# Performance work log

Measured on AMD Instinct MI355X. Metric: run time of the kernel, lower is better.

Reference implementation:

```python
import functools
import jax, jax.numpy as jnp
from jax import lax

D_MODEL = 1024
BATCH = 32
SEQ = 256
DEPTH = 1
DEC_BATCH = 8
DEC_SEQ = 1024
PAST_LEN = 256

GRID_W = 64
N_HEADS = 8
N_KV_HEADS = 2
HEAD_DIM = 64
GROUP = N_HEADS // N_KV_HEADS
ATTN_W = N_HEADS * HEAD_DIM
KV_W = N_KV_HEADS * HEAD_DIM
WINDOW = 128
ATTN_SCALE = HEAD_DIM ** -0.5
ROPE_BASE = 10000.0
ROPE_PAIRS_AXIS = HEAD_DIM // 4
D_RNN = 512
N_RNN_BLOCKS = 8
RNN_BLOCK = D_RNN // N_RNN_BLOCKS
CONV_W = 4
CONV_LEFT = 2
RG_C = 8.0
D_MIX = ATTN_W + D_RNN
D_IN = ATTN_W + 2 * KV_W + 2 * D_RNN
N_MOD = 6
PEER_HEADS = 8
N_KEYS = 128
N_EXPERTS = N_KEYS * N_KEYS
PEER_DQ = 256
PEER_TOPK = 16
PEER_BLOCK = 128
EPS = 1e-6


def rms_norm(x, g):
    xf = x.astype(jnp.float32)
    y = xf * lax.rsqrt(jnp.mean(xf * xf, axis=-1, keepdims=True) + EPS)
    return (y * g.astype(jnp.float32)).astype(x.dtype)


def modulated_norm(x, g, shift, scale):
    return rms_norm(x, g) * (1 + scale) + shift


def adaln_mods(cvec, w_mod, b_mod):
    m = jnp.einsum('...d,de->...e', jax.nn.silu(cvec), w_mod) + b_mod
    return jnp.split(m, N_MOD, axis=-1)


def centred_dwconv(x, conv_w, conv_b):
    S = x.shape[1]
    xp = jnp.pad(x, ((0, 0), (CONV_LEFT, CONV_W - 1 - CONV_LEFT), (0, 0)))
    y = conv_b
    for j in range(CONV_W):
        y = y + xp[:, j:j + S] * conv_w[j]
    return y


def mixer_inputs(h, w_in, conv_w, conv_b):
    B, S = h.shape[:2]
    p = jnp.einsum('bsd,dp->bsp', h, w_in)
    q, k, v, xr, yg = jnp.split(p, [ATTN_W, ATTN_W + KV_W, ATTN_W + 2 * KV_W, ATTN_W + 2 * KV_W + D_RNN], axis=-1)
    q = q.reshape(B, S, N_HEADS, HEAD_DIM)
    k = k.reshape(B, S, N_KV_HEADS, HEAD_DIM)
    v = v.reshape(B, S, N_KV_HEADS, HEAD_DIM)
    xr = centred_dwconv(xr, conv_w, conv_b)
    return q, k, v, xr, yg


def block_diag(x, w):
    xb = x.reshape(x.shape[:-1] + (N_RNN_BLOCKS, RNN_BLOCK))
    return jnp.einsum('bsnc,ncd->bsnd', xb, w).reshape(x.shape)


def _lin_combine(left, right):
    a1, b1 = left
    a2, b2 = right
    return (a1 * a2, a2 * b1 + b2)


def rglru_direction(xr, w_a, b_a, w_i, b_i, lam, h0, reverse):
    xf = xr.astype(jnp.float32)
    r = jax.nn.sigmoid(block_diag(xf, w_a) + b_a)
    gi = jax.nn.sigmoid(block_diag(xf, w_i) + b_i)
    log_a = -RG_C * r * jax.nn.softplus(-lam.astype(jnp.float32))
    a = jnp.exp(log_a)
    b = jnp.sqrt(-jnp.expm1(2.0 * log_a)) * gi * xf
    a_cum, b_cum = lax.associative_scan(_lin_combine, (a, b), reverse=reverse, axis=1)
    return a_cum * h0[:, None, :].astype(jnp.float32) + b_cum


def rglru_mixer(xr, yg, rg_w_a, rg_b_a, rg_w_i, rg_b_i, rg_lambda, h0_f, h0_b):
    hf = rglru_direction(xr, rg_w_a[0], rg_b_a[0], rg_w_i[0], rg_b_i[0], rg_lambda[0], h0_f, False)
    hb = rglru_direction(xr, rg_w_a[1], rg_b_a[1], rg_w_i[1], rg_b_i[1], rg_lambda[1], h0_b, True)
    o = ((hf + hb) * jax.nn.gelu(yg.astype(jnp.float32))).astype(xr.dtype)
    return o, hf[:, -1], hb[:, 0]


def axial_rope(rows):
    row = jnp.repeat(jnp.arange(rows, dtype=jnp.float32), GRID_W)
    col = jnp.tile(jnp.arange(GRID_W, dtype=jnp.float32), rows)
    inv = ROPE_BASE ** (-jnp.arange(ROPE_PAIRS_AXIS, dtype=jnp.float32) / ROPE_PAIRS_AXIS)
    ang = jnp.concatenate([row[:, None] * inv, col[:, None] * inv], axis=-1)
    return jnp.cos(ang), jnp.sin(ang)


def apply_rope(x, cos, sin):
    xf = x.astype(jnp.float32)
    c = cos[None, :, None, :]
    s = sin[None, :, None, :]
    x1, x2 = xf[..., :HEAD_DIM // 2], xf[..., HEAD_DIM // 2:]
    return jnp.concatenate([x1 * c - x2 * s, x2 * c + x1 * s], axis=-1).astype(x.dtype)


def context_attention(q, k, v, sink):
    B, S = q.shape[:2]
    qg = q.reshape(B, S, N_KV_HEADS, GROUP, HEAD_DIM)
    s = jnp.einsum('bqkgd,bckd->bkgqc', qg, k).astype(jnp.float32) * ATTN_SCALE
    sk = jnp.broadcast_to(sink.astype(jnp.float32).reshape(1, N_KV_HEADS, GROUP, 1, 1), s.shape[:-1] + (1,))
    p = jax.nn.softmax(jnp.concatenate([s, sk], axis=-1), axis=-1)[..., :-1]
    o = jnp.einsum('bkgqc,bckd->bqkgd', p.astype(v.dtype), v)
    return o.reshape(B, S, ATTN_W)


def band_blocks(t, nb):
    B = t.shape[0]
    tp = jnp.pad(t, ((0, 0), (WINDOW, WINDOW), (0, 0), (0, 0))).reshape(B, nb + 2, WINDOW, N_KV_HEADS, HEAD_DIM)
    return jnp.concatenate([tp[:, :-2], tp[:, 1:-1], tp[:, 2:]], axis=2)


def latent_attention(q, k, v, sink, *, cos, sin, k_ctx, v_ctx):
    B, S = q.shape[:2]
    nb = S // WINDOW
    q = apply_rope(q, cos, sin)
    k = apply_rope(k, cos, sin)
    qb = q.reshape(B, nb, WINDOW, N_KV_HEADS, GROUP, HEAD_DIM)
    k_band = band_blocks(k, nb)
    v_band = band_blocks(v, nb)
    s_band = jnp.einsum('bnqkgd,bnckd->bkgnqc', qb, k_band).astype(jnp.float32) * ATTN_SCALE
    s_ctx = jnp.einsum('bnqkgd,bckd->bkgnqc', qb, k_ctx).astype(jnp.float32) * ATTN_SCALE
    blk = jnp.arange(nb)[:, None, None]
    qpos = blk * WINDOW + jnp.arange(WINDOW)[None, :, None]
    kpos = (blk - 1) * WINDOW + jnp.arange(3 * WINDOW)[None, None, :]
    mask = (jnp.abs(qpos - kpos) <= WINDOW) & (kpos >= 0) & (kpos < S)
    s_band = jnp.where(mask, s_band, -jnp.inf)
    sk = jnp.broadcast_to(sink.astype(jnp.float32).reshape(1, N_KV_HEADS, GROUP, 1, 1, 1), s_ctx.shape[:-1] + (1,))
    p = jax.nn.softmax(jnp.concatenate([s_band, s_ctx, sk], axis=-1), axis=-1)
    n_band = 3 * WINDOW
    n_ctx = k_ctx.shape[1]
    p_band = p[..., :n_band].astype(v.dtype)
    p_ctx = p[..., n_band:n_band + n_ctx].astype(v.dtype)
    o = (jnp.einsum('bkgnqc,bnckd->bnqkgd', p_band, v_band)
         + jnp.einsum('bkgnqc,bckd->bnqkgd', p_ctx, v_ctx))
    return o.reshape(B, S, ATTN_W)


def peer(h, w_query, sub_keys, u_tab, v_tab):
    B, S, D = h.shape
    xt = h.reshape((B * S) // PEER_BLOCK, PEER_BLOCK, D)

    def retrieve(xb):
        q = jnp.einsum('td,dhq->thq', xb, w_query)
        q1, q2 = jnp.split(q, 2, axis=-1)
        s1 = jnp.einsum('thq,hkq->thk', q1, sub_keys[:, 0]).astype(jnp.float32)
        s2 = jnp.einsum('thq,hkq->thk', q2, sub_keys[:, 1]).astype(jnp.float32)
        v1, i1 = lax.top_k(s1, PEER_TOPK)
        v2, i2 = lax.top_k(s2, PEER_TOPK)
        cand = (v1[..., :, None] + v2[..., None, :]).reshape(PEER_BLOCK, PEER_HEADS, PEER_TOPK * PEER_TOPK)
        cid = (i1[..., :, None] * N_KEYS + i2[..., None, :]).reshape(PEER_BLOCK, PEER_HEADS, PEER_TOPK * PEER_TOPK)
        best, pos = lax.top_k(cand, PEER_TOPK)
        eid = jnp.take_along_axis(cid, pos, axis=-1)
        g = jax.nn.softmax(best, axis=-1)
        u = jnp.take(u_tab, eid, axis=0)
        act = jax.nn.gelu(jnp.einsum('td,thkd->thk', xb, u).astype(jnp.float32))
        vv = jnp.take(v_tab, eid, axis=0)
        return jnp.einsum('thk,thkd->td', (g * act).astype(vv.dtype), vv)

    return lax.map(retrieve, xt).reshape(B, S, D)


def trunk_layer(x, mods, lw, attend, h0_f, h0_b):
    (g_mix, g_ffn, w_in, conv_w, conv_b, rg_w_a, rg_b_a, rg_w_i, rg_b_i, rg_lambda,
     attn_sink, w_out, pq, psk, pu, pv) = lw
    sh1, sc1, ga1, sh2, sc2, ga2 = mods
    h = modulated_norm(x, g_mix, sh1, sc1)
    q, k, v, xr, yg = mixer_inputs(h, w_in, conv_w, conv_b)
    o_att = attend(q, k, v, attn_sink)
    o_rnn, hf, hb = rglru_mixer(xr, yg, rg_w_a, rg_b_a, rg_w_i, rg_b_i, rg_lambda, h0_f, h0_b)
    mix = jnp.concatenate([o_att, o_rnn.astype(o_att.dtype)], axis=-1)
    x = x + ga1 * jnp.einsum('bsm,md->bsd', mix, w_out)
    h2 = modulated_norm(x, g_ffn, sh2, sc2)
    x = x + ga2 * peer(h2, pq, psk, pu, pv)
    return x, k, v, hf, hb


def setup_inputs(seed: int = 0) -> dict:
    key = jax.random.key(seed)
    ks = jax.random.split(key, 32)
    f32 = jnp.float32
    nrm = lambda k, shape, s: jax.random.normal(k, shape, f32) * s
    a0 = jax.random.uniform(ks[13], (DEPTH, 2, D_RNN), f32, 0.9, 0.999)
    sig = a0 ** (1.0 / RG_C)
    rg_lambda = jnp.log(sig) - jnp.log1p(-sig)
    return {
        "x_prompt": nrm(ks[0], (BATCH, SEQ, D_MODEL), 1.0),
        "x_sample": nrm(ks[1], (DEC_BATCH, DEC_SEQ, D_MODEL), 1.0),
        "cache_k": nrm(ks[2], (DEC_BATCH, DEPTH, PAST_LEN, N_KV_HEADS, HEAD_DIM), 1.0),
        "cache_v": nrm(ks[3], (DEC_BATCH, DEPTH, PAST_LEN, N_KV_HEADS, HEAD_DIM), 1.0),
        "state_rnn": nrm(ks[4], (DEC_BATCH, DEPTH, 2, D_RNN), 0.5),
        "c": nrm(ks[5], (DEC_BATCH, D_MODEL), 1.0),
        "c_ctx": nrm(ks[6], (D_MODEL,), 1.0),
        "w_mod": nrm(ks[7], (DEPTH, D_MODEL, N_MOD * D_MODEL), 0.5 * D_MODEL ** -0.5),
        "b_mod": nrm(ks[8], (DEPTH, N_MOD * D_MODEL), 0.02),
        "g_norm_mix": 1.0 + nrm(ks[9], (DEPTH, D_MODEL), 0.1),
        "g_norm_ffn": 1.0 + nrm(ks[10], (DEPTH, D_MODEL), 0.1),
        "w_in": nrm(ks[11], (DEPTH, D_MODEL, D_IN), D_MODEL ** -0.5),
        "conv_w": nrm(ks[12], (DEPTH, CONV_W, D_RNN), CONV_W ** -0.5),
        "conv_b": nrm(ks[14], (DEPTH, D_RNN), 0.02),
        "rg_w_a": nrm(ks[15], (DEPTH, 2, N_RNN_BLOCKS, RNN_BLOCK, RNN_BLOCK), RNN_BLOCK ** -0.5),
        "rg_b_a": nrm(ks[16], (DEPTH, 2, D_RNN), 0.02),
        "rg_w_i": nrm(ks[17], (DEPTH, 2, N_RNN_BLOCKS, RNN_BLOCK, RNN_BLOCK), RNN_BLOCK ** -0.5),
        "rg_b_i": nrm(ks[18], (DEPTH, 2, D_RNN), 0.02),
        "rg_lambda": rg_lambda,
        "attn_sink": nrm(ks[19], (DEPTH, N_HEADS), 0.5),
        "w_out": nrm(ks[20], (DEPTH, D_MIX, D_MODEL), D_MIX ** -0.5),
        "peer_w_query": nrm(ks[21], (DEPTH, D_MODEL, PEER_HEADS, PEER_DQ), D_MODEL ** -0.5),
        "peer_sub_keys": nrm(ks[22], (DEPTH, PEER_HEADS, 2, N_KEYS, PEER_DQ // 2), (PEER_DQ // 2) ** -0.5),
        "peer_u": nrm(ks[23], (DEPTH, N_EXPERTS, D_MODEL), D_MODEL ** -0.5),
        "peer_v": nrm(ks[24], (DEPTH, N_EXPERTS, D_MODEL), PEER_HEADS ** -0.5),
        "g_final": 1.0 + nrm(ks[25], (D_MODEL,), 0.1),
    }


def reference(x_prompt, x_sample, cache_k, cache_v, state_rnn, c, c_ctx, w_mod, b_mod,
              g_norm_mix, g_norm_ffn, w_in, conv_w, conv_b, rg_w_a, rg_b_a, rg_w_i, rg_b_i,
              rg_lambda, attn_sink, w_out, peer_w_query, peer_sub_keys, peer_u, peer_v, g_final):
    n_lat = x_sample.shape[1]
# ... rest of the reference not shown
```

## Files before the change

kernel.hip:

```cpp
#include <hip/hip_runtime.h>
#include <cstdio>
#include <cstdint>

#ifndef MK_DUP
#define MK_DUP -1
#endif
#ifndef MK_DRY_SKIP
#define MK_DRY_SKIP 0
#endif
#ifndef MK_N_LAUNCHES
#define MK_N_LAUNCHES 1
#endif

namespace pg8 {
#define PG8_LAS __attribute__((address_space(3)))
typedef unsigned short bf16_t;
typedef short bf16x8 __attribute__((ext_vector_type(8)));
typedef float f32x4 __attribute__((ext_vector_type(4)));
typedef unsigned u32x4 __attribute__((ext_vector_type(4)));
typedef unsigned u32x2 __attribute__((ext_vector_type(2)));
constexpr int BM = 256, BK = 64, HALF = 128, HTB = HALF * BK * 2, STAGE_BYTES = 8 * HTB, NXCD = 8, WGM = 8;

__host__ __device__ __forceinline__ int lds_byte(int r, int c) { const int st = (r >> 4) * 2 + (c >> 5), rr = r & 15, cc = c & 31, ob = rr * 64 + cc * 2; return st * 1024 + (ob ^ (((ob >> 9) & 1) << 5)); }
__host__ __device__ __forceinline__ void stage_rc(int b, int& R, int& C) { const int st = b / 1024, sb = b % 1024, swz = sb ^ (((sb >> 9) & 1) << 5); R = (st >> 1) * 16 + swz / 64; C = (st & 1) * 32 + (swz % 64) / 2; }
// ... 284 lines not shown
    }
    __syncthreads();
}

struct Args { const float* in[26]; float* out; unsigned char* ws; int ph_lo, ph_hi, li, pad; };

struct Frame {
    unsigned char* lds;
    int tid, lane, wave, vcu, G;
    const float* const* in;
    float* out; unsigned char* ws;
};
enum { I_XP = 0, I_XS, I_CK, I_CV, I_SRNN, I_C, I_CCTX, I_WMOD, I_BMOD, I_GMIX, I_GFFN, I_WIN, I_CONVW, I_CONVB, I_RGWA, I_RGBA, I_RGWI, I_RGBI, I_RGLAM, I_SINK, I_WOUT, I_PWQ, I_PSK, I_PU, I_PV, I_GFINAL };
constexpr size_t O_Y = 0, O_NEWK = (size_t)NTOK * DM, O_NEWV = O_NEWK + (size_t)NCTX * 128, O_NEWRNN = O_NEWV + (size_t)NCTX * 128;

__device__ __forceinline__ int mod_index(int tok) { return tok < NCTX ? 0 : 1 + ((tok - NCTX) >> 10); }
__device__ __forceinline__ const float* x_row(const Frame& F, int tok) { return tok < NCTX ? F.in[I_XP] + (size_t)tok * DM : F.in[I_XS] + (size_t)(tok - NCTX) * DM; }

__device__ __forceinline__ int hw_lane() { int l; asm volatile("v_mbcnt_lo_u32_b32 %0, -1, 0\n\tv_mbcnt_hi_u32_b32 %0, -1, %0" : "=v"(l)); return l; }
#define REFRESH_IDS(F) do { F.lane = hw_lane(); F.tid = F.wave * 64 + F.lane; } while (0)
template <class RowMap>
__device__ __forceinline__ void p0_transpose_item(const float* W, int K, int N, bf16* WT, float* scr, int item, int lane, RowMap rowmap, float scale = 1.f) {
    const int nblk = N / 32, kb = item / nblk, nb = item % nblk, k0 = 64 * kb, n0 = 32 * nb;
#pragma unroll 8
    for (int i = 0; i < 32; ++i) { const int kk = 2 * i + (lane >> 5); scr[kk * 33 + (lane & 31)] = W[(size_t)(k0 + kk) * N + n0 + (lane & 31)]; }
    __builtin_amdgcn_s_waitcnt(0xC07F); asm volatile("" ::: "memory");
    const int c = lane & 7;
#pragma unroll
    for (int j = 0; j < 4; ++j) { const int n = (lane >> 3) + 8 * j; const float* s = scr + (8 * c) * 33 + n;
        v4u o; o.x = pk2(s[0 * 33] * scale, s[1 * 33] * scale); o.y = pk2(s[2 * 33] * scale, s[3 * 33] * scale); o.z = pk2(s[4 * 33] * scale, s[5 * 33] * scale); o.w = pk2(s[6 * 33] * scale, s[7 * 33] * scale);
        *(v4u*)(WT + (size_t)rowmap(n0 + n) * K + k0 + 8 * c) = o; }
    __builtin_amdgcn_s_waitcnt(0xC07F); asm volatile("" ::: "memory");
}
struct MapId { __device__ __forceinline__ int operator()(int n) const { return n; } };
struct MapWin { __device__ __forceinline__ int operator()(int n) const { if (n >= 640) return n; const int hb = n & ~63, o = n & 63; return hb + ((o & 31) << 1) + (o >> 5); } };

__device__ __forceinline__ bool u_in_p2(int G) { return 2 * G - (NTOK / 256) * (D_IN / 256) == 64 && G == 256; }
__device__ __forceinline__ void quant_rows(Frame& F, int it_lo, int it_hi, int w, int nw) {
    const int lane = F.lane;
    for (int it0 = it_lo + 4 * w; it0 < it_hi; it0 += 4 * nw) {
        f32x4 a[4][4];
#pragma unroll
        for (int r = 0; r < 4; ++r) { const int it = it0 + r, tb = it >> 14, row = it & 16383;
            const float* src = (tb ? F.in[I_PV] : F.in[I_PU]) + (size_t)row * DM + 16 * lane;
#pragma unroll
            for (int j = 0; j < 4; ++j) a[r][j] = *(const f32x4*)(src + 4 * j); }
        float am[4];
#pragma unroll
// ... 13 lines not shown
#pragma unroll
                    for (int c = 0; c < 8; ++c) { int q = (int)rintf(a[r][2 * h + (c >> 2)][c & 3] * inv); q = q > 7 ? 7 : (q < -7 ? -7 : q); w |= ((unsigned)((c & 1) ? q : q + 8) & 0xfu) << (4 * c); }
                    o2[h] = w; }
                *(v2u*)(F.ws + WS_V + (size_t)row * (DM / 2) + 8 * lane) = o2;
                if (lane == 0) ((float*)(F.ws + WS_SV))[row] = am[r] * (1.f / 7.f);
            } else {
                const float inv = am[r] > 0.f ? 7.f / am[r] : 0.f;
                v2u o2;
#pragma unroll
                for (int h = 0; h < 2; ++h) { unsigned w = 0;
#pragma unroll
                    for (int c = 0; c < 8; ++c) { int q = (int)rintf(a[r][2 * h + (c >> 2)][c & 3] * inv); q = q > 7 ? 7 : (q < -7 ? -7 : q); w |= ((unsigned)q & 0xfu) << (4 * c); }
                    o2[h] = w; }
                *(v2u*)(F.ws + WS_U + (size_t)row * (DM / 2) + 8 * lane) = o2;
                if (lane == 0) ((float*)(F.ws + WS_SU))[row] = am[r] * (1.f / 7.f);
            } }
    }
}

__device__ __forceinline__ void p0_phase(Frame& F) {
    float* ldsf = (float*)F.lds;
    const int tid = F.tid, lane = F.lane, wave = F.wave, v = F.vcu;
    if (v < 192) {
        for (int i = tid; i < NMODV * DM; i += 512) { const int j = i >> 10, d = i & 1023; const float c = (j == 0) ? F.in[I_CCTX][d] : F.in[I_C][(j - 1) * DM + d]; ldsf[i] = c * sigmoidf_(c); }
        __syncthreads();
        const int e0 = 32 * v, c4 = tid & 7, kq = tid >> 3;
        float acc[NMODV][4];
#pragma unroll
        for (int j = 0; j < NMODV; ++j) { acc[j][0] = 0.f; acc[j][1] = 0.f; acc[j][2] = 0.f; acc[j][3] = 0.f; }
        const float* wm = F.in[I_WMOD] + e0 + 4 * c4;
#pragma unroll 4
        for (int kk = 0; kk < 16; ++kk) { const int k = kq * 16 + kk; const f32x4 w = *(const f32x4*)(wm + (size_t)k * MODW);
#pragma unroll
            for (int j = 0; j < NMODV; ++j) { const float s = ldsf[j * DM + k]; acc[j][0] += s * w[0]; acc[j][1] += s * w[1]; acc[j][2] += s * w[2]; acc[j][3] += s * w[3]; } }
#pragma unroll
        for (int j = 0; j < NMODV; ++j)
#pragma unroll
            for (int i = 0; i < 4; ++i) { float a = acc[j][i]; a += __shfl_xor(a, 8); a += __shfl_xor(a, 16); a += __shfl_xor(a, 32); acc[j][i] = a; }
        float* red = ldsf + NMODV * DM;
        if (lane < 8) {
#pragma unroll
            for (int j = 0; j < NMODV; ++j)
#pragma unroll
                for (int i = 0; i < 4; ++i) red[(wave * NMODV + j) * 32 + 4 * c4 + i] = acc[j][i];
        }
        __syncthreads();
        if (tid < NMODV * 32) { const int j = tid >> 5, col = tid & 31; float s = F.in[I_BMOD][e0 + col];
#pragma unroll
            for (int w = 0; w < 8; ++w) s += red[(w * NMODV + j) * 32 + col];
            ((float*)(F.ws + WS_MODS))[j * MODW + e0 + col] = s; }
        __syncthreads();
    }
    if (v < 256) {
        const int hh = v >> 4, dt = v & 15, d0 = 64 * dt;
        float* At = ldsf;
        float* Bkt = ldsf + 128 * 64;
        const float* wq = F.in[I_PWQ] + hh * 128;
        const float* sk = F.in[I_PSK] + (size_t)hh * 128 * 128;
#pragma unroll
        for (int i = 0; i < 4; ++i) { const int f = tid + 512 * i, d = f & 63, q4 = f >> 6; const f32x4 a = *(const f32x4*)(wq + (size_t)(d0 + d) * 2048 + 4 * q4);
            At[(4 * q4 + 0) * 64 + d] = a[0]; At[(4 * q4 + 1) * 64 + d] = a[1]; At[(4 * q4 + 2) * 64 + d] = a[2]; At[(4 * q4 + 3) * 64 + d] = a[3]; }
#pragma unroll
        for (int i = 0; i < 8; ++i) { const int f = tid + 512 * i, key = f & 127, q4 = f >> 7; const f32x4 b = *(const f32x4*)(sk + (size_t)key * 128 + 4 * q4);
            Bkt[(4 * q4 + 0) * 128 + key] = b[0]; Bkt[(4 * q4 + 1) * 128 + key] = b[1]; Bkt[(4 * q4 + 2) * 128 + key] = b[2]; Bkt[(4 * q4 + 3) * 128 + key] = b[3]; }
        __syncthreads();
        const int dg = tid & 15, kg = tid >> 4;
        float acc[4][4];
#pragma unroll
        for (int i = 0; i < 4; ++i)
#pragma unroll
            for (int j = 0; j < 4; ++j) acc[i][j] = 0.f;
#pragma unroll 4
        for (int q = 0; q < 128; ++q) { const f32x4 a = *(const f32x4*)(At + q * 64 + 4 * dg); const f32x4 b = *(const f32x4*)(Bkt + q * 128 + 4 * kg);
#pragma unroll
            for (int i = 0; i < 4; ++i)
#pragma unroll
                for (int j = 0; j < 4; ++j) acc[i][j] += a[i] * b[j]; }
        bf16* WcT = (bf16*)(F.ws + WS_WC);
#pragma unroll
        for (int j = 0; j < 4; ++j) { v2u o; o.x = pk2(acc[0][j], acc[1][j]); o.y = pk2(acc[2][j], acc[3][j]);
            *(v2u*)(WcT + (size_t)(hh * 128 + 4 * kg + j) * DM + d0 + 4 * dg) = o; }
        __syncthreads();
    }
    const int gw = v * NWAVES + wave, NGW = F.G * NWAVES;
    float* scr = ldsf + wave * 4096;
    {
        constexpr int I_IN = (DM / 64) * (D_IN / 32), I_OUT = (DM / 64) * (DM / 32), I_RG = 32 * 2;
        constexpr int NIT = I_IN + I_OUT + I_RG;
        for (int it = gw; it < NIT; it += NGW) {
            int r = it;
            if (r < I_IN) { p0_transpose_item(F.in[I_WIN], DM, D_IN, (bf16*)(F.ws + WS_WIN), scr, r, lane, MapWin()); continue; } r -= I_IN;
            if (r < I_OUT) { p0_transpose_item(F.in[I_WOUT], DM, DM, (bf16*)(F.ws + WS_WOUT), scr, r, lane, MapId()); continue; } r -= I_OUT;
            { const int mm = r >> 1, sub = r & 1, dir = mm >> 4, n = (mm >> 1) & 7, gate = mm & 1;
              const float* src = (gate ? F.in[I_RGWI] : F.in[I_RGWA]) + (size_t)(dir * 8 + n) * 4096;
              bf16* dst = (bf16*)(F.ws + WS_RGW) + (size_t)((dir * 8 + n) * 2 + gate) * 4096;
              p0_transpose_item(src, 64, 64, dst, scr, sub, lane, MapId(), -LOG2E); }
        }
    }
    quant_rows(F, u_in_p2(F.G) ? 16384 : 0, 2 * 16384, gw, NGW);
    const int gt = v * 512 + tid, NGT = F.G * 512;
    for (int e = gt; e < 8 * 256 * 128; e += NGT) {
        const int c = e & 127, bp = e >> 7, kvh = c >> 6, p = c & 63, old = (p & 1) ? 32 + (p >> 1) : (p >> 1);
        ((bf16*)(F.ws + WS_CK))[e] = (bf16)f2bf(F.in[I_CK][(size_t)bp * 128 + kvh * 64 + old]);
    }
    for (int e = gt; e < 8 * 256 * 128; e += NGT) {
        const int pos = e & 255, d = (e >> 8) & 63, kvh = (e >> 14) & 1, b = e >> 15;
        ((bf16*)(F.ws + WS_CVT))[e] = (bf16)f2bf(F.in[I_CV][(size_t)(b * 256 + pos) * 128 + kvh * 64 + d]);
    }
    for (int e = gt; e < 1024 * 32; e += NGT) {
        const int s = e >> 5, i = e & 31, row = s >> 6, col = s & 63;
        const float inv = powf(10000.0f, -(float)(i & 15) / 16.0f);
        const float ang = (i < 16 ? (float)row : (float)col) * inv;
        f32x2 cs; cs.x = cosf(ang); cs.y = sinf(ang);
        ((f32x2*)(F.ws + WS_ROPE))[e] = cs;
    }
}

__device__ __forceinline__ void bias_items(Frame& F) {
    const int gw = F.vcu * NWAVES + F.wave, NGW = F.G * NWAVES, lane = F.lane;
    const float* mods = (const float*)(F.ws + WS_MODS); const bf16* WcT = (const bf16*)(F.ws + WS_WC); float* BIAS = (float*)(F.ws + WS_BIAS);
    for (int n = gw; n < 2048; n += NGW) {
        const v4u a = *(const v4u*)(WcT + (size_t)n * DM + 16 * lane), b = *(const v4u*)(WcT + (size_t)n * DM + 16 * lane + 8);
        float w[16];
        w[0] = bflo(a.x); w[1] = bfhi(a.x); w[2] = bflo(a.y); w[3] = bfhi(a.y); w[4] = bflo(a.z); w[5] = bfhi(a.z); w[6] = bflo(a.w); w[7] = bfhi(a.w);
        w[8] = bflo(b.x); w[9] = bfhi(b.x); w[10] = bflo(b.y); w[11] = bfhi(b.y); w[12] = bflo(b.z); w[13] = bfhi(b.z); w[14] = bflo(b.w); w[15] = bfhi(b.w);
#pragma unroll 1
        for (int j = 0; j < NMODV; ++j) { const float* sh = mods + (size_t)j * MODW + 3 * DM + 16 * lane; float d = 0.f;
#pragma unroll
            for (int q = 0; q < 4; ++q) { const f32x4 v = *(const f32x4*)(sh + 4 * q); d += v[0] * w[4 * q] + v[1] * w[4 * q + 1] + v[2] * w[4 * q + 2] + v[3] * w[4 * q + 3]; }
            d = wave_sum(d); if (lane == 0) BIAS[j * 2048 + n] = d; }
    }
}
__device__ __forceinline__ void norm_phase(Frame& F, int which) {
    const int gw = F.vcu * NWAVES + F.wave, NGW = F.G * NWAVES, lane = F.lane;
    const float* mods = (const float*)(F.ws + WS_MODS);
    const float* g = F.in[which ? I_GFFN : I_GMIX];
    bf16* H = (bf16*)(F.ws + WS_H);
    for (int tok = gw; tok < NTOK; tok += NGW) {
        const float* xr = which ? F.out + O_Y + (size_t)tok * DM : x_row(F, tok);
        const float* mv = mods + (size_t)mod_index(tok) * MODW + (which ? 3 * DM : 0);
        f32x4 v[4]; float ss = 0.f;
#pragma unroll
        for (int j = 0; j < 4; ++j) { v[j] = *(const f32x4*)(xr + 256 * j + 4 * lane); ss += (v[j][0] * v[j][0] + v[j][1] * v[j][1]) + (v[j][2] * v[j][2] + v[j][3] * v[j][3]); }
        const float rstd = 1.f / sqrtf(wave_sum(ss) * (1.f / DM) + EPS);
#pragma unroll
        for (int j = 0; j < 4; ++j) { const int e = 256 * j + 4 * lane;
            const f32x4 gg = *(const f32x4*)(g + e), sh = *(const f32x4*)(mv + e), sc = *(const f32x4*)(mv + DM + e);
            f32x4 o;
#pragma unroll
            for (int i = 0; i < 4; ++i) o[i] = v[j][i] * rstd * gg[i] * (1.f + sc[i]) + sh[i];
            v2u w; w.x = pk2(o[0], o[1]); w.y = pk2(o[2], o[3]); *(v2u*)(H + (size_t)tok * DM + e) = w; }
    }
}

struct EpiInProj {
    static constexpr bool PERM = true;
    bf16 *q, *k, *vT, *xr, *yg; float *newk, *newv; const f32x4* rope4;
    __device__ __forceinline__ void operator()(const f32x4 (&acc)[2][2][4][2], const pg8::Unit& u, int wr, int wc, int fr, int fq) const {
        const bool lat = u.pm >= 32;
        const int pn = u.pn;
// ... 57 lines not shown
#pragma unroll
            for (int h4 = 0; h4 < 4; ++h4) {
                const int ai = h4 >> 1;
                f32x4 xv[2][2];
#pragma unroll
                for (int mm = 0; mm < 2; ++mm) { const float* xr = xbase + (size_t)(ai * 128 + (2 * (h4 & 1) + mm) * 16) * DM + c; xv[mm][0] = *(const f32x4*)xr; xv[mm][1] = *(const f32x4*)(xr + 4); }
                asm volatile("" ::: "memory");
#pragma unroll
                for (int mm = 0; mm < 2; ++mm) {
                    const int m = 2 * (h4 & 1) + mm;
                    const size_t off = (size_t)(row0 + ai * 128 + m * 16) * DM + c;
                    const f32x4 o0 = xv[mm][0] + gv0 * acc[ai][bj][m][0], o1 = xv[mm][1] + gv1 * acc[ai][bj][m][1];
                    { v4u xw; xw.x = pk2(o0[0], o0[1]); xw.y = pk2(o0[2], o0[3]); xw.z = pk2(o1[0], o1[1]); xw.w = pk2(o1[2], o1[3]); *(v4u*)(x1 + off) = xw; }
                    ssq[ai][m] += ((o0[0] * o0[0] + o0[1] * o0[1]) + (o0[2] * o0[2] + o0[3] * o0[3])) + ((o1[0] * o1[0] + o1[1] * o1[1]) + (o1[2] * o1[2] + o1[3] * o1[3]));
                    const f32x4 t0 = o0 * g20, t1 = o1 * g21; v4u w; w.x = pk2(t0[0], t0[1]); w.y = pk2(t0[2], t0[3]); w.z = pk2(t1[0], t1[1]); w.w = pk2(t1[2], t1[3]);
                    *(v4u*)(ap + off) = w;
                }
                asm volatile("" ::: "memory");
            }
        }
#pragma unroll
        for (int ai = 0; ai < 2; ++ai)
#pragma unroll
            for (int m = 0; m < 4; ++m) { float v = ssq[ai][m]; v += __shfl_xor(v, 16); v += __shfl_xor(v, 32);
                if (fq == 0) ssp[(size_t)(row0 + ai * 128 + m * 16) * 16 + u.pn * 4 + wc] = v; }
    }
};
struct EpiScores {
    static constexpr bool PERM = true;
    bf16* sc; const float* ssp; const float* bias;
    __device__ __forceinline__ void operator()(const f32x4 (&acc)[2][2][4][2], const pg8::Unit& u, int wr, int wc, int fr, int fq) const {
        const int mi = u.pm < 32 ? 0 : 1 + ((u.pm - 32) >> 2);
        const int row0 = u.pm * 256 + wr * 64 + fr;
        f32x4 b0[2], b1[2];
#pragma unroll
        for (int bj = 0; bj < 2; ++bj) { const int c = u.pn * 256 + bj * 128 + wc * 32 + 8 * fq; b0[bj] = *(const f32x4*)(bias + (size_t)mi * 2048 + c); b1[bj] = *(const f32x4*)(bias + (size_t)mi * 2048 + c + 4); }
#pragma unroll
        for (int h2 = 0; h2 < 4; ++h2) {
            const int ai = h2 >> 1;
            f32x4 sp[2][4];
#pragma unroll
            for (int mm = 0; mm < 2; ++mm)
#pragma unroll
                for (int q = 0; q < 4; ++q) sp[mm][q] = *((const f32x4*)(ssp + (size_t)(row0 + ai * 128 + (2 * (h2 & 1) + mm) * 16) * 16) + q);
            asm volatile("" ::: "memory");
#pragma unroll
            for (int mm = 0; mm < 2; ++mm) {
// ... 52 lines not shown
        __syncthreads();
        f32x16 p0, p1;
#pragma unroll
        for (int r = 0; r < 16; ++r) { p0[r] = 0.f; p1[r] = 0.f; }
#pragma unroll
        for (int ks = 0; ks < 4; ++ks) {
            const int sw = ((2 * ks + hi) ^ (r32 & 7)) * 16;
            const bf16x8 a0 = *(const bf16x8*)(ldsK + r32 * 128 + sw);
            const bf16x8 a1 = *(const bf16x8*)(ldsK + (32 + r32) * 128 + sw);
            p0 = __builtin_amdgcn_mfma_f32_32x32x16_bf16(a0, qf[ks], p0, 0, 0, 0);
            p1 = __builtin_amdgcn_mfma_f32_32x32x16_bf16(a1, qf[ks], p1, 0, 0, 0);
        }
        if (t + 1 < ntile) AT_LOAD(t + 1);
        if (band && lat && (kbase < q0 + 63 - 128 || kbase + 63 > q0 + 128)) {
#pragma unroll
            for (int r = 0; r < 16; ++r) { const int kp = kbase + crow(r, hi); int d0 = qpos - kp; d0 = d0 < 0 ? -d0 : d0; int d1 = qpos - kp - 32; d1 = d1 < 0 ? -d1 : d1;
                if (d0 > 128) p0[r] = -INFINITY; if (d1 > 128) p1[r] = -INFINITY; }
        }
        float tm = p0[0];
#pragma unroll
        for (int r = 1; r < 16; ++r) tm = fmaxf(tm, p0[r]);
#pragma unroll
        for (int r = 0; r < 16; ++r) tm = fmaxf(tm, p1[r]);
        tm = fmaxf(tm, __shfl_xor(tm, 32));
        const float mn = fmaxf(mrun, tm), alpha = __builtin_amdgcn_exp2f(mrun - mn); mrun = mn;
        float ls = 0.f;
#pragma unroll
        for (int r = 0; r < 16; ++r) { p0[r] = __builtin_amdgcn_exp2f(p0[r] - mn); p1[r] = __builtin_amdgcn_exp2f(p1[r] - mn); ls += p0[r] + p1[r]; o0[r] *= alpha; o1[r] *= alpha; }
        lrun = lrun * alpha + ls;
        bf16x8 pf[4];
#pragma unroll
        for (int s = 0; s < 2; ++s) {
            v4u w0, w1;
            w0.x = pk2(p0[8 * s + 0], p0[8 * s + 1]); w0.y = pk2(p0[8 * s + 2], p0[8 * s + 3]); w0.z = pk2(p0[8 * s + 4], p0[8 * s + 5]); w0.w = pk2(p0[8 * s + 6], p0[8 * s + 7]);
            w1.x = pk2(p1[8 * s + 0], p1[8 * s + 1]); w1.y = pk2(p1[8 * s + 2], p1[8 * s + 3]); w1.z = pk2(p1[8 * s + 4], p1[8 * s + 5]); w1.w = pk2(p1[8 * s + 6], p1[8 * s + 7]);
            pf[s] = __builtin_bit_cast(bf16x8, w0); pf[2 + s] = __builtin_bit_cast(bf16x8, w1);
        }
#pragma unroll
        for (int s4 = 0; s4 < 4; ++s4) {
#pragma unroll
            for (int dt = 0; dt < 2; ++dt) {
                const int d = 32 * dt + r32;
                const v2u lo = *(const v2u*)(ldsV + d * 128 + (((2 * s4) ^ (d & 7)) * 16) + 8 * hi);
                const v2u hi2 = *(const v2u*)(ldsV + d * 128 + (((2 * s4 + 1) ^ (d & 7)) * 16) + 8 * hi);
                v4u vf4; vf4.x = lo.x; vf4.y = lo.y; vf4.z = hi2.x; vf4.w = hi2.y;
                const bf16x8 vf = __builtin_bit_cast(bf16x8, vf4);
                if (dt == 0) o0 = __builtin_amdgcn_mfma_f32_32x32x16_bf16(vf, pf[s4], o0, 0, 0, 0);
                else o1 = __builtin_amdgcn_mfma_f32_32x32x16_bf16(vf, pf[s4], o1, 0, 0, 0);
            }
        }
    }
    const float ltot = lrun + __shfl_xor(lrun, 32), inv = 1.f / ltot;
    bf16* mix = (bf16*)(F.ws + WS_MIX) + (size_t)(tokbase + qpos) * DM + head * 64;
#pragma unroll
    for (int g4 = 0; g4 < 4; ++g4) {
        v2u w; w.x = pk2(o0[4 * g4] * inv, o0[4 * g4 + 1] * inv); w.y = pk2(o0[4 * g4 + 2] * inv, o0[4 * g4 + 3] * inv);
        *(v2u*)(mix + 8 * g4 + 4 * hi) = w;
        v2u w2; w2.x = pk2(o1[4 * g4] * inv, o1[4 * g4 + 1] * inv); w2.y = pk2(o1[4 * g4 + 2] * inv, o1[4 * g4 + 3] * inv);
        *(v2u*)(mix + 32 + 8 * g4 + 4 * hi) = w2;
    }
    __syncthreads();
}

constexpr int RL_HALF = 49152;
constexpr int RL_XCB = 32768;
constexpr int RL_AGG = 98304;
constexpr int RL_CARRY = RL_AGG + 8192;
constexpr int RL_CW = RL_CARRY + 512;
constexpr int RL_WG = RL_CW + 1280;
static_assert(RL_WG + 32768 <= LDSCTL_OFF, "RNN LDS map");
__device__ __forceinline__ float fsigmoid(float x) { return __builtin_amdgcn_rcpf(1.f + __expf(-x)); }
__device__ __forceinline__ float gelu_fast(float x) { const float y = 0.7978845608028654f * (x + 0.044715f * x * x * x); const float e = __expf(2.f * y); return x - x * __builtin_amdgcn_rcpf(1.f + e); }

template <bool REV>
__device__ __forceinline__ void scan_prep(const float (&a)[16], const float (&b)[16], int h, float (&Apre)[4], float (&Bpre)[4], float& At, float& Bt) {
    float Ao[4], Bo[4], Ap[4], Bp[4];
#pragma unroll
    for (int g = 0; g < 4; ++g) { float A = 1.f, B = 0.f;
#pragma unroll
        for (int ii = 0; ii < 4; ++ii) { const int r = 4 * g + (REV ? 3 - ii : ii); B = a[r] * B + b[r]; A = a[r] * A; }
        Ao[g] = A; Bo[g] = B; }
#pragma unroll
    for (int g = 0; g < 4; ++g) { Ap[g] = __shfl_xor(Ao[g], 32); Bp[g] = __shfl_xor(Bo[g], 32); }
    const bool ownfirst = REV ? (h == 1) : (h == 0);
    float Ac = 1.f, Bc = 0.f;
#pragma unroll
    for (int gi = 0; gi < 4; ++gi) { const int g = REV ? 3 - gi : gi;
        const float A1 = ownfirst ? Ao[g] : Ap[g], B1 = ownfirst ? Bo[g] : Bp[g], A2 = ownfirst ? Ap[g] : Ao[g], B2 = ownfirst ? Bp[g] : Bo[g];
        const float Ac1 = A1 * Ac, Bc1 = A1 * Bc + B1;
        Apre[g] = ownfirst ? Ac : Ac1; Bpre[g] = ownfirst ? Bc : Bc1;
        Ac = A2 * Ac1; Bc = A2 * Bc1 + B2; }
    At = Ac; Bt = Bc;
}
template <bool REV>
__device__ __forceinline__ void scan_finish(const float (&a)[16], const float (&b)[16], const float (&Apre)[4], const float (&Bpre)[4], float hin, float* hp, int hi) {
#pragma unroll
    for (int g = 0; g < 4; ++g) { float hc = Apre[g] * hin + Bpre[g];
#pragma unroll
        for (int ii = 0; ii < 4; ++ii) { const int r = 4 * g + (REV ? 3 - ii : ii); hc = a[r] * hc + b[r]; hp[(size_t)crow(r, hi) * 512] = hc; } }
}

template <bool REV>
__device__ __forceinline__ void rnn_dir(Frame& F, bool lat, int seq, int n) {
    const int lane = F.lane, w4 = F.wave & 3, r32 = lane & 31, hi = lane >> 5, dirh = REV ? 1 : 0;
    const int S = lat ? SEQ_L : SEQ_C, tokbase = lat ? NCTX + seq * SEQ_L : seq * SEQ_C, nchunk = S / 128;
    unsigned char* hb = F.lds + dirh * RL_HALF;
// ... 76 lines not shown
    if (!lat && last_tile && hi == 0) { float* o = F.out + O_NEWRNN + (size_t)(seq * 2 + dirh) * 512 + n * 64; o[r32] = newcarry[0]; o[32 + r32] = newcarry[1]; }
}

__device__ __forceinline__ void rnn_unit(Frame& F, bool lat, int seq, int n) {
    const int tid = F.tid;
    const int S = lat ? SEQ_L : SEQ_C, tokbase = lat ? NCTX + seq * SEQ_L : seq * SEQ_C;
    __syncthreads();
    { float* CW = (float*)(F.lds + RL_CW); float* CARRY = (float*)(F.lds + RL_CARRY);
      if (tid < 320) CW[tid] = tid < 256 ? F.in[I_CONVW][(tid >> 6) * 512 + n * 64 + (tid & 63)] : F.in[I_CONVB][n * 64 + (tid - 256)];
      if (tid < 128) CARRY[tid] = lat ? F.in[I_SRNN][(size_t)(seq * 2 + (tid >> 6)) * 512 + n * 64 + (tid & 63)] : 0.f;
      const bf16* rgw = (const bf16*)(F.ws + WS_RGW);
#pragma unroll
      for (int i = 0; i < 4; ++i) { const int q = tid + 512 * i, ch = q & 7, d = (q >> 3) & 63, gate = (q >> 9) & 1, dir = q >> 10;
          const v4u w = *(const v4u*)(rgw + (size_t)((dir * 8 + n) * 2 + gate) * 4096 + d * 64 + ch * 8);
          *(v4u*)(F.lds + RL_WG + dir * 16384 + gate * 8192 + d * 128 + ((ch ^ (d & 7)) * 16)) = w; } }
    __syncthreads();
    if (F.wave < 4) rnn_dir<false>(F, lat, seq, n); else rnn_dir<true>(F, lat, seq, n);
    __syncthreads();
    { const int c4 = tid & 15, tk = tid >> 4;
      const float* HF = (const float*)(F.ws + WS_HF) + (size_t)tokbase * 512 + n * 64 + 4 * c4;
      const float* HB = (const float*)(F.ws + WS_H) + (size_t)tokbase * 512 + n * 64 + 4 * c4;
      const bf16* YG = (const bf16*)(F.ws + WS_YG) + (size_t)tokbase * 512 + n * 64 + 4 * c4;
      bf16* MIX = (bf16*)(F.ws + WS_MIX) + (size_t)tokbase * DM + 512 + n * 64 + 4 * c4;
      for (int t0 = tk; t0 < S; t0 += 32) {
          const f32x4 a = *(const f32x4*)(HF + (size_t)t0 * 512), b = *(const f32x4*)(HB + (size_t)t0 * 512); const v2u y = *(const v2u*)(YG + (size_t)t0 * 512);
          v2u o; o.x = pk2((a[0] + b[0]) * gelu_fast(bflo(y.x)), (a[1] + b[1]) * gelu_fast(bfhi(y.x))); o.y = pk2((a[2] + b[2]) * gelu_fast(bflo(y.y)), (a[3] + b[3]) * gelu_fast(bfhi(y.y)));
          *(v2u*)(MIX + (size_t)t0 * DM) = o; } }
    __syncthreads();
}

#ifndef MK_P3_TYPES
#define MK_P3_TYPES 15
#endif
__device__ __forceinline__ void p3_phase(Frame& F, int types = 15) {
    const int v = F.vcu;
#pragma unroll 1
    for (int i = 0; i < 832; ++i) {
        int type, idx;
        if (F.G == 256) {
            if (v < 64) { if (i > 0) break; type = 0; idx = v; }
            else { if (i >= 6) break; const int j = v - 64, sl = i >> 1, rep = i & 1; type = 1 + sl;
                const bool extra = sl == 0 ? (j < 64) : (sl == 1 ? (j >= 64 && j < 128) : (j >= 128));
                if (rep && !extra) continue; idx = rep ? 192 + (j - 64 * sl) : j; }
        } else { const int it = v + i * F.G; if (it >= 832) break;
            if (it < 64) { type = 0; idx = it; } else if (it < 320) { type = 1; idx = it - 64; } else if (it < 576) { type = 2; idx = it - 320; } else { type = 3; idx = it - 576; } }
        if (!((types >> type) & 1)) continue;
        const bool lat = type < 2;
        Frame L = F; asm volatile("" : "+v"(L.tid)); L.lane = L.tid & 63;
        asm volatile("" : "+s"(L.ws), "+s"(L.out));
        if ((type & 1) == 0) rnn_unit(L, lat, idx >> 3, idx & 7);
// ... 430 lines not shown
```

Before: 574.3 us.

## Batch global loads, use MFMA split-bf16 for PEER key product, DPP reductions

Several phases now issue all their global loads into registers before consuming them: the weight transpose, the modulation matvec, the bias dot products, the RNN output mix and a new blocked norm path. The aim is more memory-level parallelism and less load latency. The PEER query-by-subkey product moves from an fp32 LDS-tiled outer-product loop to 32x32x16 bf16 MFMA. It uses a hi/lo split (three MFMAs) to keep near-fp32 accuracy. Cross-lane shuffles are replaced with DPP/permlane helpers. The cost is higher register pressure and slightly different rounding in the PEER product.

```diff
diff --git a/kernel.hip b/kernel.hip
--- a/kernel.hip
+++ b/kernel.hip
@@ -330,8 +330,11 @@
 template <class RowMap>
 __device__ __forceinline__ void p0_transpose_item(const float* W, int K, int N, bf16* WT, float* scr, int item, int lane, RowMap rowmap, float scale = 1.f) {
     const int nblk = N / 32, kb = item / nblk, nb = item % nblk, k0 = 64 * kb, n0 = 32 * nb;
-#pragma unroll 8
-    for (int i = 0; i < 32; ++i) { const int kk = 2 * i + (lane >> 5); scr[kk * 33 + (lane & 31)] = W[(size_t)(k0 + kk) * N + n0 + (lane & 31)]; }
+    { float tv[32];
+#pragma unroll
+      for (int i = 0; i < 32; ++i) tv[i] = W[(size_t)(k0 + 2 * i + (lane >> 5)) * N + n0 + (lane & 31)];
+#pragma unroll
+      for (int i = 0; i < 32; ++i) scr[(2 * i + (lane >> 5)) * 33 + (lane & 31)] = tv[i]; }
     __builtin_amdgcn_s_waitcnt(0xC07F); asm volatile("" ::: "memory");
     const int c = lane & 7;
 #pragma unroll
@@ -391,21 +394,28 @@
     float* ldsf = (float*)F.lds;
     const int tid = F.tid, lane = F.lane, wave = F.wave, v = F.vcu;
     if (v < 192) {
-        for (int i = tid; i < NMODV * DM; i += 512) { const int j = i >> 10, d = i & 1023; const float c = (j == 0) ? F.in[I_CCTX][d] : F.in[I_C][(j - 1) * DM + d]; ldsf[i] = c * sigmoidf_(c); }
+        { float cv[NMODV * DM / 512];
+#pragma unroll
+          for (int t = 0; t < NMODV * DM / 512; ++t) { const int i = tid + 512 * t, j = i >> 10, d = i & 1023; cv[t] = (j == 0) ? F.in[I_CCTX][d] : F.in[I_C][(j - 1) * DM + d]; }
+#pragma unroll
+          for (int t = 0; t < NMODV * DM / 512; ++t) ldsf[tid + 512 * t] = cv[t] * sigmoidf_(cv[t]); }
         __syncthreads();
         const int e0 = 32 * v, c4 = tid & 7, kq = tid >> 3;
         float acc[NMODV][4];
 #pragma unroll
         for (int j = 0; j < NMODV; ++j) { acc[j][0] = 0.f; acc[j][1] = 0.f; acc[j][2] = 0.f; acc[j][3] = 0.f; }
         const float* wm = F.in[I_WMOD] + e0 + 4 * c4;
-#pragma unroll 4
-        for (int kk = 0; kk < 16; ++kk) { const int k = kq * 16 + kk; const f32x4 w = *(const f32x4*)(wm + (size_t)k * MODW);
+        f32x4 wv[16];
+#pragma unroll
+        for (int kk = 0; kk < 16; ++kk) wv[kk] = *(const f32x4*)(wm + (size_t)(kq * 16 + kk) * MODW);
+#pragma unroll
+        for (int kk = 0; kk < 16; ++kk) { const int k = kq * 16 + kk; const f32x4 w = wv[kk];
 #pragma unroll
             for (int j = 0; j < NMODV; ++j) { const float s = ldsf[j * DM + k]; acc[j][0] += s * w[0]; acc[j][1] += s * w[1]; acc[j][2] += s * w[2]; acc[j][3] += s * w[3]; } }
 #pragma unroll
         for (int j = 0; j < NMODV; ++j)
 #pragma unroll
-            for (int i = 0; i < 4; ++i) { float a = acc[j][i]; a += __shfl_xor(a, 8); a += __shfl_xor(a, 16); a += __shfl_xor(a, 32); acc[j][i] = a; }
+            for (int i = 0; i < 4; ++i) { float a = acc[j][i]; a += dppf_<0x128>(a); a += xrow16_(a); a += xhalf32_(a); acc[j][i] = a; }
         float* red = ldsf + NMODV * DM;
         if (lane < 8) {
 #pragma unroll
@@ -421,35 +431,30 @@
         __syncthreads();
     }
     if (v < 256) {
-        const int hh = v >> 4, dt = v & 15, d0 = 64 * dt;
-        float* At = ldsf;
-        float* Bkt = ldsf + 128 * 64;
-        const float* wq = F.in[I_PWQ] + hh * 128;
-        const float* sk = F.in[I_PSK] + (size_t)hh * 128 * 128;
-#pragma unroll
-        for (int i = 0; i < 4; ++i) { const int f = tid + 512 * i, d = f & 63, q4 = f >> 6; const f32x4 a = *(const f32x4*)(wq + (size_t)(d0 + d) * 2048 + 4 * q4);
-            At[(4 * q4 + 0) * 64 + d] = a[0]; At[(4 * q4 + 1) * 64 + d] = a[1]; At[(4 * q4 + 2) * 64 + d] = a[2]; At[(4 * q4 + 3) * 64 + d] = a[3]; }
-#pragma unroll
-        for (int i = 0; i < 8; ++i) { const int f = tid + 512 * i, key = f & 127, q4 = f >> 7; const f32x4 b = *(const f32x4*)(sk + (size_t)key * 128 + 4 * q4);
-            Bkt[(4 * q4 + 0) * 128 + key] = b[0]; Bkt[(4 * q4 + 1) * 128 + key] = b[1]; Bkt[(4 * q4 + 2) * 128 + key] = b[2]; Bkt[(4 * q4 + 3) * 128 + key] = b[3]; }
-        __syncthreads();
-        const int dg = tid & 15, kg = tid >> 4;
-        float acc[4][4];
-#pragma unroll
-        for (int i = 0; i < 4; ++i)
-#pragma unroll
-            for (int j = 0; j < 4; ++j) acc[i][j] = 0.f;
-#pragma unroll 4
-        for (int q = 0; q < 128; ++q) { const f32x4 a = *(const f32x4*)(At + q * 64 + 4 * dg); const f32x4 b = *(const f32x4*)(Bkt + q * 128 + 4 * kg);
-#pragma unroll
-            for (int i = 0; i < 4; ++i)
-#pragma unroll
-                for (int j = 0; j < 4; ++j) acc[i][j] += a[i] * b[j]; }
-        bf16* WcT = (bf16*)(F.ws + WS_WC);
-#pragma unroll
-        for (int j = 0; j < 4; ++j) { v2u o; o.x = pk2(acc[0][j], acc[1][j]); o.y = pk2(acc[2][j], acc[3][j]);
-            *(v2u*)(WcT + (size_t)(hh * 128 + 4 * kg + j) * DM + d0 + 4 * dg) = o; }
-        __syncthreads();
+        const int hh = v >> 4, dt = v & 15, dm = wave & 1, kn = wave >> 1, r32 = lane & 31, hi = lane >> 5;
+        const float* ap = F.in[I_PWQ] + (size_t)(64 * dt + 32 * dm + r32) * 2048 + hh * 128 + 8 * hi;
+        const float* bp = F.in[I_PSK] + (size_t)hh * 128 * 128 + (size_t)(32 * kn + r32) * 128 + 8 * hi;
+        f32x4 ar[8][2], br[8][2];
+#pragma unroll
+        for (int ks = 0; ks < 8; ++ks) { ar[ks][0] = *(const f32x4*)(ap + 16 * ks); ar[ks][1] = *(const f32x4*)(ap + 16 * ks + 4); br[ks][0] = *(const f32x4*)(bp + 16 * ks); br[ks][1] = *(const f32x4*)(bp + 16 * ks + 4); }
+        f32x16 acc;
+#pragma unroll
+        for (int r = 0; r < 16; ++r) acc[r] = 0.f;
+#pragma unroll
+        for (int ks = 0; ks < 8; ++ks) {
+            v4u ah, al, bh, bl;
+#pragma unroll
+            for (int p2 = 0; p2 < 4; ++p2) { const float a0 = ar[ks][p2 >> 1][2 * (p2 & 1)], a1 = ar[ks][p2 >> 1][2 * (p2 & 1) + 1], b0 = br[ks][p2 >> 1][2 * (p2 & 1)], b1 = br[ks][p2 >> 1][2 * (p2 & 1) + 1];
+                const unsigned pah = pk2(a0, a1), pbh = pk2(b0, b1);
+                ah[p2] = pah; al[p2] = pk2(a0 - bflo(pah), a1 - bfhi(pah)); bh[p2] = pbh; bl[p2] = pk2(b0 - bflo(pbh), b1 - bfhi(pbh)); }
+            const bf16x8 fah = __builtin_bit_cast(bf16x8, ah), fal = __builtin_bit_cast(bf16x8, al), fbh = __builtin_bit_cast(bf16x8, bh), fbl = __builtin_bit_cast(bf16x8, bl);
+            acc = __builtin_amdgcn_mfma_f32_32x32x16_bf16(fal, fbh, acc, 0, 0, 0);
+            acc = __builtin_amdgcn_mfma_f32_32x32x16_bf16(fah, fbl, acc, 0, 0, 0);
+            acc = __builtin_amdgcn_mfma_f32_32x32x16_bf16(fah, fbh, acc, 0, 0, 0);
+        }
+        bf16* WcT = (bf16*)(F.ws + WS_WC) + (size_t)(hh * 128 + 32 * kn + r32) * DM + 64 * dt + 32 * dm + 4 * hi;
+#pragma unroll
+        for (int g = 0; g < 4; ++g) { v2u o; o.x = pk2(acc[4 * g], acc[4 * g + 1]); o.y = pk2(acc[4 * g + 2], acc[4 * g + 3]); *(v2u*)(WcT + 8 * g) = o; }
     }
     const int gw = v * NWAVES + wave, NGW = F.G * NWAVES;
     float* scr = ldsf + wave * 4096;
@@ -493,11 +498,22 @@
         float w[16];
         w[0] = bflo(a.x); w[1] = bfhi(a.x); w[2] = bflo(a.y); w[3] = bfhi(a.y); w[4] = bflo(a.z); w[5] = bfhi(a.z); w[6] = bflo(a.w); w[7] = bfhi(a.w);
         w[8] = bflo(b.x); w[9] = bfhi(b.x); w[10] = bflo(b.y); w[11] = bfhi(b.y); w[12] = bflo(b.z); w[13] = bfhi(b.z); w[14] = bflo(b.w); w[15] = bfhi(b.w);
-#pragma unroll 1
-        for (int j = 0; j < NMODV; ++j) { const float* sh = mods + (size_t)j * MODW + 3 * DM + 16 * lane; float d = 0.f;
-#pragma unroll
-            for (int q = 0; q < 4; ++q) { const f32x4 v = *(const f32x4*)(sh + 4 * q); d += v[0] * w[4 * q] + v[1] * w[4 * q + 1] + v[2] * w[4 * q + 2] + v[3] * w[4 * q + 3]; }
-            d = wave_sum(d); if (lane == 0) BIAS[j * 2048 + n] = d; }
+        f32x4 sv[NMODV][4];
+#pragma unroll
+        for (int j = 0; j < NMODV; ++j) { const float* sh = mods + (size_t)j * MODW + 3 * DM + 16 * lane;
+#pragma unroll
+            for (int q = 0; q < 4; ++q) sv[j][q] = *(const f32x4*)(sh + 4 * q); }
+        float dd[NMODV];
+#pragma unroll
+        for (int j = 0; j < NMODV; ++j) { float d = 0.f;
+#pragma unroll
+            for (int q = 0; q < 4; ++q) d += sv[j][q][0] * w[4 * q] + sv[j][q][1] * w[4 * q + 1] + sv[j][q][2] * w[4 * q + 2] + sv[j][q][3] * w[4 * q + 3];
+            dd[j] = d; }
+#pragma unroll
+        for (int j = 0; j < NMODV; ++j) dd[j] = wave_sum(dd[j]);
+        if (lane == 0) {
+#pragma unroll
+            for (int j = 0; j < NMODV; ++j) BIAS[j * 2048 + n] = dd[j]; }
     }
 }
 __device__ __forceinline__ void norm_phase(Frame& F, int which) {
@@ -505,6 +521,38 @@
     const float* mods = (const float*)(F.ws + WS_MODS);
     const float* g = F.in[which ? I_GFFN : I_GMIX];
     bf16* H = (bf16*)(F.ws + WS_H);
+    if (NTOK % (NGW * 4) == 0) {
+        const int tpw = NTOK / NGW, t0 = gw * tpw;
+        const float* mv = mods + (size_t)mod_index(t0) * MODW + (which ? 3 * DM : 0);
+        f32x4 gs[4], sh[4];
+#pragma unroll
+        for (int j = 0; j < 4; ++j) { const int e = 256 * j + 4 * lane; const f32x4 gg = *(const f32x4*)(g + e), sc = *(const f32x4*)(mv + DM + e); sh[j] = *(const f32x4*)(mv + e);
+#pragma unroll
+            for (int i = 0; i < 4; ++i) gs[j][i] = gg[i] * (1.f + sc[i]); }
+#pragma unroll 1
+        for (int tb = t0; tb < t0 + tpw; tb += 4) {
+            f32x4 v[4][4]; float ss[4];
+#pragma unroll
+            for (int r = 0; r < 4; ++r) { const float* xr = which ? F.out + O_Y + (size_t)(tb + r) * DM : x_row(F, tb + r);
+#pragma unroll
+                for (int j = 0; j < 4; ++j) v[r][j] = *(const f32x4*)(xr + 256 * j + 4 * lane); }
+#pragma unroll
+            for (int r = 0; r < 4; ++r) { float a = 0.f;
+#pragma unroll
+                for (int j = 0; j < 4; ++j) a += (v[r][j][0] * v[r][j][0] + v[r][j][1] * v[r][j][1]) + (v[r][j][2] * v[r][j][2] + v[r][j][3] * v[r][j][3]);
+                ss[r] = a; }
+#pragma unroll
+            for (int r = 0; r < 4; ++r) ss[r] = wave_sum(ss[r]);
+#pragma unroll
+            for (int r = 0; r < 4; ++r) { const float rstd = 1.f / sqrtf(ss[r] * (1.f / DM) + EPS);
+#pragma unroll
+                for (int j = 0; j < 4; ++j) { f32x4 o;
+#pragma unroll
+                    for (int i = 0; i < 4; ++i) o[i] = v[r][j][i] * rstd * gs[j][i] + sh[j][i];
+                    v2u w; w.x = pk2(o[0], o[1]); w.y = pk2(o[2], o[3]); *(v2u*)(H + (size_t)(tb + r) * DM + 256 * j + 4 * lane) = w; } }
+        }
+        return;
+    }
     for (int tok = gw; tok < NTOK; tok += NGW) {
         const float* xr = which ? F.out + O_Y + (size_t)tok * DM : x_row(F, tok);
         const float* mv = mods + (size_t)mod_index(tok) * MODW + (which ? 3 * DM : 0);
@@ -608,7 +656,7 @@
 #pragma unroll
         for (int ai = 0; ai < 2; ++ai)
 #pragma unroll
-            for (int m = 0; m < 4; ++m) { float v = ssq[ai][m]; v += __shfl_xor(v, 16); v += __shfl_xor(v, 32);
+            for (int m = 0; m < 4; ++m) { float v = ssq[ai][m]; v += xrow16_(v); v += xhalf32_(v);
                 if (fq == 0) ssp[(size_t)(row0 + ai * 128 + m * 16) * 16 + u.pn * 4 + wc] = v; }
     }
 };
@@ -707,7 +755,7 @@
         for (int r = 1; r < 16; ++r) tm = fmaxf(tm, p0[r]);
 #pragma unroll
         for (int r = 0; r < 16; ++r) tm = fmaxf(tm, p1[r]);
-        tm = fmaxf(tm, __shfl_xor(tm, 32));
+        tm = fmaxf(tm, xhalf32_(tm));
         const float mn = fmaxf(mrun, tm), alpha = __builtin_amdgcn_exp2f(mrun - mn); mrun = mn;
         float ls = 0.f;
 #pragma unroll
@@ -735,7 +783,7 @@
             }
         }
     }
-    const float ltot = lrun + __shfl_xor(lrun, 32), inv = 1.f / ltot;
+    const float ltot = lrun + xhalf32_(lrun), inv = 1.f / ltot;
     bf16* mix = (bf16*)(F.ws + WS_MIX) + (size_t)(tokbase + qpos) * DM + head * 64;
 #pragma unroll
     for (int g4 = 0; g4 < 4; ++g4) {
@@ -766,7 +814,7 @@
         for (int ii = 0; ii < 4; ++ii) { const int r = 4 * g + (REV ? 3 - ii : ii); B = a[r] * B + b[r]; A = a[r] * A; }
         Ao[g] = A; Bo[g] = B; }
 #pragma unroll
-    for (int g = 0; g < 4; ++g) { Ap[g] = __shfl_xor(Ao[g], 32); Bp[g] = __shfl_xor(Bo[g], 32); }
+    for (int g = 0; g < 4; ++g) { Ap[g] = xhalf32_(Ao[g]); Bp[g] = xhalf32_(Bo[g]); }
     const bool ownfirst = REV ? (h == 1) : (h == 0);
     float Ac = 1.f, Bc = 0.f;
 #pragma unroll
@@ -889,10 +937,15 @@
       const float* HB = (const float*)(F.ws + WS_H) + (size_t)tokbase * 512 + n * 64 + 4 * c4;
       const bf16* YG = (const bf16*)(F.ws + WS_YG) + (size_t)tokbase * 512 + n * 64 + 4 * c4;
       bf16* MIX = (bf16*)(F.ws + WS_MIX) + (size_t)tokbase * DM + 512 + n * 64 + 4 * c4;
-      for (int t0 = tk; t0 < S; t0 += 32) {
-          const f32x4 a = *(const f32x4*)(HF + (size_t)t0 * 512), b = *(const f32x4*)(HB + (size_t)t0 * 512); const v2u y = *(const v2u*)(YG + (size_t)t0 * 512);
-          v2u o; o.x = pk2((a[0] + b[0]) * gelu_fast(bflo(y.x)), (a[1] + b[1]) * gelu_fast(bfhi(y.x))); o.y = pk2((a[2] + b[2]) * gelu_fast(bflo(y.y)), (a[3] + b[3]) * gelu_fast(bfhi(y.y)));
-          *(v2u*)(MIX + (size_t)t0 * DM) = o; } }
+#pragma unroll 1
+      for (int t0 = tk; t0 < S; t0 += 256) {
+          f32x4 a[8], b[8]; v2u y[8];
+#pragma unroll
+          for (int u = 0; u < 8; ++u) { const size_t t = (size_t)(t0 + 32 * u); a[u] = *(const f32x4*)(HF + t * 512); b[u] = *(const f32x4*)(HB + t * 512); y[u] = *(const v2u*)(YG + t * 512); }
+#pragma unroll
+          for (int u = 0; u < 8; ++u) { v2u o; o.x = pk2((a[u][0] + b[u][0]) * gelu_fast(bflo(y[u].x)), (a[u][1] + b[u][1]) * gelu_fast(bfhi(y[u].x)));
+              o.y = pk2((a[u][2] + b[u][2]) * gelu_fast(bflo(y[u].y)), (a[u][3] + b[u][3]) * gelu_fast(bfhi(y[u].y)));
+              *(v2u*)(MIX + (size_t)(t0 + 32 * u) * DM) = o; } } }
     __syncthreads();
 }
 
```

After: 561.5 us. 1.02x faster.
